# Performance work log

Measured on AMD Instinct MI355X. Metric: run time of the kernel, lower is better.

The kernel has to match this reference:

```python
import math
import jax, jax.numpy as jnp
from jax import lax

D_MODEL = 1024
BATCH = 1
SEQ = 16384
DEPTH = 2

GRID_W = 64
CTX_LEN = 256
HEAD_DIM = 64
MIX_WIDTH = D_MODEL
NA_WIDTH = MIX_WIDTH // 4
NA_HEADS = NA_WIDTH // HEAD_DIM
NA_WIN_ROWS = 8
NA_WIN_COLS = 16
SSD_WIDTH = MIX_WIDTH // 2
SSD_HEADDIM = 64
SSD_HEADS = SSD_WIDTH // SSD_HEADDIM
SSD_GROUPS = 2
SSD_HEADS_PER_GROUP = SSD_HEADS // SSD_GROUPS
SSD_STATE = 128
SSD_CONV = 5
SSD_CHUNK = 128
SSD_CONV_CH = SSD_WIDTH + 2 * SSD_GROUPS * SSD_STATE
GQA_WIDTH = MIX_WIDTH - NA_WIDTH - SSD_WIDTH
GQA_Q_HEADS = GQA_WIDTH // HEAD_DIM
GQA_KV_HEADS = GQA_Q_HEADS // 2
GQA_REP = GQA_Q_HEADS // GQA_KV_HEADS
Q_BLOCK = 128
ROPE_THETA = 10000.0
ROPE_PAIRS = HEAD_DIM // 4
NA_IN = 3 * NA_WIDTH
SSD_IN = SSD_WIDTH + SSD_CONV_CH + 2 * SSD_HEADS
GQA_IN = GQA_WIDTH + 2 * GQA_KV_HEADS * HEAD_DIM
IN_WIDTH = NA_IN + SSD_IN + GQA_IN
FFN_HIDDEN = -(-(8 * D_MODEL) // (3 * 256)) * 256
EPS = 1e-6


def rms_norm(x, w):
    xf = x.astype(jnp.float32)
    y = xf * lax.rsqrt(jnp.mean(xf * xf, axis=-1, keepdims=True) + EPS)
    return y.astype(x.dtype) * w


def axial_rope(x, rows, cols):
    freqs = ROPE_THETA ** (-jnp.arange(ROPE_PAIRS, dtype=jnp.float32) / ROPE_PAIRS)

    def rotate(xh, pos):
        ang = pos[:, None] * freqs[None, :]
        ang = jnp.concatenate([ang, ang], axis=-1)[None, :, None, :]
        cos = jnp.cos(ang).astype(xh.dtype)
        sin = jnp.sin(ang).astype(xh.dtype)
        x1, x2 = jnp.split(xh, 2, axis=-1)
        return xh * cos + jnp.concatenate([-x2, x1], axis=-1) * sin

    half = HEAD_DIM // 2
    return jnp.concatenate([rotate(x[..., :half], rows), rotate(x[..., half:], cols)], axis=-1)


def gqa_softmax_attention(q, k, v):
    s = jnp.einsum('bqgrd,bkgd->bgrqk', q, k) * (HEAD_DIM ** -0.5)
    p = jax.nn.softmax(s.astype(jnp.float32), axis=-1).astype(v.dtype)
    return jnp.einsum('bgrqk,bkgd->bqgrd', p, v)


def neighbourhood_attention(u, u_c, rpb, ctx_out):
    b, l, _ = u.shape
    lc = u_c.shape[1]
    rows = l // GRID_W
    wh = min(NA_WIN_ROWS, rows)
    q, k, v = [t.reshape(b, rows, GRID_W, NA_HEADS, HEAD_DIM) for t in jnp.split(u, 3, axis=-1)]
    qc, kc, vc = [t.reshape(b, lc, NA_HEADS, HEAD_DIM) for t in jnp.split(u_c, 3, axis=-1)]
    scale = HEAD_DIM ** -0.5
    r = jnp.arange(rows)
    col = jnp.arange(GRID_W)
    r_start = jnp.clip(r - wh // 2, 0, rows - wh)
    rows_idx = r_start[:, None] + jnp.arange(wh)[None, :]
    c_start = jnp.clip(col - NA_WIN_COLS // 2, 0, GRID_W - NA_WIN_COLS)
    in_win = (col[None, :] >= c_start[:, None]) & (col[None, :] < c_start[:, None] + NA_WIN_COLS)
    dr = rows_idx - r[:, None] + NA_WIN_ROWS - 1
    dc = jnp.clip(col[None, :] - col[:, None] + NA_WIN_COLS - 1, 0, 2 * NA_WIN_COLS - 2)
    bias = rpb[:, dr[:, None, :, None], dc[None, :, None, :]].transpose(1, 0, 2, 3, 4)
    kb = k[:, rows_idx]
    vb = v[:, rows_idx]
    s_win = jnp.einsum('brqhd,brswhd->brhqsw', q, kb) * scale + bias[None]
    s_win = jnp.where(in_win[:, None, :], s_win, -jnp.inf)
    s_ctx = jnp.einsum('brqhd,bkhd->brhqk', q, kc) * scale
    n_win = wh * GRID_W
    s = jnp.concatenate([s_win.reshape(b, rows, NA_HEADS, GRID_W, n_win), s_ctx], axis=-1)
    p = jax.nn.softmax(s.astype(jnp.float32), axis=-1).astype(v.dtype)
    p_win = p[..., :n_win].reshape(b, rows, NA_HEADS, GRID_W, wh, GRID_W)
    p_ctx = p[..., n_win:]
    y = jnp.einsum('brhqsw,brswhd->brqhd', p_win, vb) + jnp.einsum('brhqk,bkhd->brqhd', p_ctx, vc)
    y = y.reshape(b, l, NA_WIDTH)
    y_c = None
    if ctx_out:
        y_c = gqa_softmax_attention(qc[:, :, :, None, :], kc, vc).reshape(b, lc, NA_WIDTH)
    return y, y_c


def depthwise_conv(x, w, bias):
    y = lax.conv_general_dilated(x, w[:, None, :], window_strides=(1,),
                                 padding=[(SSD_CONV // 2, SSD_CONV // 2)],
                                 dimension_numbers=('NWC', 'WIO', 'NWC'),
                                 feature_group_count=x.shape[-1])
    return y + bias


def ssd_scan(xs, dt, a, bm, cm, h0):
    b, l, h, p = xs.shape
    n = bm.shape[-1]
    nc = l // SSD_CHUNK
    xr = (xs * dt[..., None]).reshape(b, nc, SSD_CHUNK, h, p)
    br = bm.reshape(b, nc, SSD_CHUNK, h, n)
    cr = cm.reshape(b, nc, SSD_CHUNK, h, n)
    a_cum = jnp.cumsum((dt * a).reshape(b, nc, SSD_CHUNK, h), axis=2)
    seg = a_cum[:, :, :, None, :] - a_cum[:, :, None, :, :]
    causal = jnp.tril(jnp.ones((SSD_CHUNK, SSD_CHUNK), dtype=bool))[None, None, :, :, None]
    decay = jnp.exp(jnp.where(causal, seg, -jnp.inf))
    g = jnp.einsum('bcthn,bcshn->bctsh', cr, br) * decay
    y_diag = jnp.einsum('bctsh,bcshp->bcthp', g, xr)
    to_end = jnp.exp(a_cum[:, :, -1:, :] - a_cum)
    chunk_states = jnp.einsum('bcsh,bcshn,bcshp->bchpn', to_end, br, xr)
    chunk_decay = jnp.exp(a_cum[:, :, -1, :])

    def step(h_prev, inp):
        dec, st = inp
        return dec[:, :, None, None] * h_prev + st, h_prev

    h_final, h_enter = lax.scan(step, h0, (chunk_decay.transpose(1, 0, 2),
                                           chunk_states.transpose(1, 0, 2, 3, 4)))
    h_enter = h_enter.transpose(1, 0, 2, 3, 4)
    y_off = jnp.einsum('bcthn,bcth,bchpn->bcthp', cr, jnp.exp(a_cum), h_enter)
    return (y_diag + y_off).reshape(b, l, h, p), h_final


def ssd_mixer(u, u_c, conv_w, conv_b, dt_bias, a_log, d_skip, norm_w, ctx_out):
    f32 = jnp.float32
    a = -jnp.exp(a_log.astype(f32))

    def prep(v):
        b, l, _ = v.shape
        z, xbc, dt_raw = jnp.split(v, [SSD_WIDTH, SSD_WIDTH + SSD_CONV_CH], axis=-1)
        xbc = jax.nn.silu(depthwise_conv(xbc, conv_w, conv_b))
        xs, bm, cm = jnp.split(xbc, [SSD_WIDTH, SSD_WIDTH + SSD_GROUPS * SSD_STATE], axis=-1)
        xs = xs.reshape(b, l, SSD_HEADS, SSD_HEADDIM).astype(f32)
        bm = jnp.repeat(bm.reshape(b, l, SSD_GROUPS, SSD_STATE), SSD_HEADS_PER_GROUP, axis=2).astype(f32)
        cm = jnp.repeat(cm.reshape(b, l, SSD_GROUPS, SSD_STATE), SSD_HEADS_PER_GROUP, axis=2).astype(f32)
        dt = jax.nn.softplus(dt_raw.reshape(b, l, 2, SSD_HEADS).astype(f32) + dt_bias.astype(f32))
        return z, xs, bm, cm, dt

    def flip(t):
        return jnp.flip(t, axis=1)

    z, xs, bm, cm, dt = prep(u)
    zc, xsc, bmc, cmc, dtc = prep(u_c)
    h0 = jnp.zeros((u.shape[0], SSD_HEADS, SSD_HEADDIM, SSD_STATE), f32)
    yc_f, hc_f = ssd_scan(xsc, dtc[:, :, 0], a[0], bmc, cmc, h0)
    yc_b, hc_b = ssd_scan(flip(xsc), flip(dtc[:, :, 1]), a[1], flip(bmc), flip(cmc), h0)
    y_f, _ = ssd_scan(xs, dt[:, :, 0], a[0], bm, cm, hc_f)
    y_b, _ = ssd_scan(flip(xs), flip(dt[:, :, 1]), a[1], flip(bm), flip(cm), hc_b)

    def finish(yf, yb_flipped, xsd, zz):
        y = yf + flip(yb_flipped) + d_skip.astype(f32)[:, None] * xsd
        y = y.reshape(zz.shape).astype(zz.dtype) * jax.nn.silu(zz)
        return rms_norm(y, norm_w)

    y = finish(y_f, y_b, xs, z)
    y_c = finish(yc_f, yc_b, xsc, zc) if ctx_out else None
    return y, y_c


def gqa_attention(u, u_c, q_norm_w, k_norm_w, ctx_out):
    b, l, _ = u.shape
    lc = u_c.shape[1]
    kv_w = GQA_KV_HEADS * HEAD_DIM

    def prep(v, n):
        q, k, vv = jnp.split(v, [GQA_WIDTH, GQA_WIDTH + kv_w], axis=-1)
        q = rms_norm(q.reshape(b, n, GQA_Q_HEADS, HEAD_DIM), q_norm_w)
        k = rms_norm(k.reshape(b, n, GQA_KV_HEADS, HEAD_DIM), k_norm_w)
        return q, k, vv.reshape(b, n, GQA_KV_HEADS, HEAD_DIM)

    q, k, v = prep(u, l)
    qc, kc, vc = prep(u_c, lc)
    t = jnp.arange(l)
    rows = (t // GRID_W).astype(jnp.float32)
    cols = (t % GRID_W).astype(jnp.float32)
    q = axial_rope(q, rows, cols)
    k = axial_rope(k, rows, cols)
    k_all = jnp.concatenate([k, kc], axis=1)
    v_all = jnp.concatenate([v, vc], axis=1)
    nb = l // Q_BLOCK
    qb = q.reshape(b, nb, Q_BLOCK, GQA_KV_HEADS, GQA_REP, HEAD_DIM).transpose(1, 0, 2, 3, 4, 5)
    o = lax.map(lambda qi: gqa_softmax_attention(qi, k_all, v_all), qb)
    y = o.transpose(1, 0, 2, 3, 4, 5).reshape(b, l, GQA_WIDTH)
    y_c = None
    if ctx_out:
        qcg = qc.reshape(b, lc, GQA_KV_HEADS, GQA_REP, HEAD_DIM)
        y_c = gqa_softmax_attention(qcg, kc, vc).reshape(b, lc, GQA_WIDTH)
    return y, y_c


def swiglu(h, w_gate, w_up, w_down):
    return (jax.nn.silu(h @ w_gate) * (h @ w_up)) @ w_down


def setup_inputs(seed: int = 0) -> dict:
    key = jax.random.key(seed)
    ks = jax.random.split(key, 26)
    f32 = jnp.float32
    L = DEPTH

    def nrm(k, shape, scale):
        return jax.random.normal(k, shape, f32) * scale

    dt0 = jnp.exp(jax.random.uniform(ks[12], (L, 2, SSD_HEADS), f32, math.log(1e-3), math.log(1e-1)))
    return {
        'x': nrm(ks[0], (BATCH, SEQ, D_MODEL), 1.0),
        'c': nrm(ks[1], (BATCH, D_MODEL), 1.0),
        'ctx': nrm(ks[2], (BATCH, CTX_LEN, D_MODEL), 1.0),
        'c_ctx': nrm(ks[3], (D_MODEL,), 1.0),
        'mod_w': nrm(ks[4], (L, D_MODEL, 6 * D_MODEL), 0.5 * D_MODEL ** -0.5),
        'mod_b': nrm(ks[5], (L, 6 * D_MODEL), 0.01),
        'norm_attn_w': 1.0 + nrm(ks[6], (L, D_MODEL), 0.05),
        'norm_ffn_w': 1.0 + nrm(ks[7], (L, D_MODEL), 0.05),
        'w_in': nrm(ks[8], (L, D_MODEL, IN_WIDTH), D_MODEL ** -0.5),
        'na_rpb': nrm(ks[9], (L, NA_HEADS, 2 * NA_WIN_ROWS - 1, 2 * NA_WIN_COLS - 1), 0.1),
        'ssd_conv_w': nrm(ks[10], (L, SSD_CONV, SSD_CONV_CH), SSD_CONV ** -0.5),
        'ssd_conv_b': nrm(ks[11], (L, SSD_CONV_CH), 0.01),
        'ssd_dt_bias': dt0 + jnp.log(-jnp.expm1(-dt0)),
        'ssd_a_log': jnp.log(jax.random.uniform(ks[13], (L, 2, SSD_HEADS), f32, 1.0, 16.0)),
        'ssd_d': 1.0 + nrm(ks[14], (L, SSD_HEADS), 0.05),
        'ssd_norm_w': 1.0 + nrm(ks[15], (L, SSD_WIDTH), 0.05),
# ... rest of the reference not shown
```

## Files before the change

kernel.hip:

```cpp
#include <hip/hip_runtime.h>
#include <hip/hip_cooperative_groups.h>
#include <cstdio>
#include <cstdint>
namespace cg = cooperative_groups;

#ifndef MULTI_LAUNCH
#define MULTI_LAUNCH 0
#endif

#define DI __device__ __forceinline__
typedef unsigned short bf16_t;
typedef short bf16x8 __attribute__((ext_vector_type(8)));
typedef short bf16x4 __attribute__((ext_vector_type(4)));
typedef float f32x16 __attribute__((ext_vector_type(16)));
typedef float f32x4 __attribute__((ext_vector_type(4)));
typedef float f32x2 __attribute__((ext_vector_type(2)));
typedef unsigned u32x4 __attribute__((ext_vector_type(4)));
typedef unsigned u32x2 __attribute__((ext_vector_type(2)));
typedef __bf16 bf16v2 __attribute__((ext_vector_type(2)));

#define MFMA32(a, b, c) __builtin_amdgcn_mfma_f32_32x32x16_bf16((a), (b), (c), 0, 0, 0)
#define MFMA16(a, b, c) __builtin_amdgcn_mfma_f32_16x16x32_bf16((a), (b), (c), 0, 0, 0)

constexpr int L_ = 16384, LC_ = 256, T_ = 16640, DM = 1024, NIN = 2832, NINP = 2944, FH = 2816, NCH = 130;
// ... 45 lines not shown
DI f32x16 zero16() { f32x16 z; for (int i = 0; i < 16; ++i) z[i] = 0.f; return z; }
template <int S> DI bf16x8 pack8(const f32x16& x) {
  u32x4 p;
  p[0] = pack2(x[8 * S + 0], x[8 * S + 1]); p[1] = pack2(x[8 * S + 2], x[8 * S + 3]);
  p[2] = pack2(x[8 * S + 4], x[8 * S + 5]); p[3] = pack2(x[8 * S + 6], x[8 * S + 7]);
  return __builtin_bit_cast(bf16x8, p);
}
DI bf16x8 cat44(u32x2 lo, u32x2 hi) { u32x4 p = {lo[0], lo[1], hi[0], hi[1]}; return __builtin_bit_cast(bf16x8, p); }
DI float shx(float v, int mask, int lane) { return __int_as_float(__builtin_amdgcn_ds_bpermute((lane ^ mask) << 2, __float_as_int(v))); }
DI float wave_sum(float v, int lane) {
#pragma unroll
  for (int o = 32; o > 0; o >>= 1) v += shx(v, o, lane);
  return v;
}

DI void mod_item(int tix, const Params& p, int it, char* smem) {
  const int tid = tix, layer = it / 96, cg64 = it % 96, col = tid & 63, kq = tid >> 6;
  const float* W = p.mod_w + (size_t)layer * DM * 6144 + cg64 * 64 + col;
  float* sc = (float*)smem;
  float* red = sc + 2048;
  __syncthreads();
  for (int i = tid; i < 1024; i += NT) { sc[i] = siluf(p.c[i]); sc[1024 + i] = siluf(p.c_ctx[i]); }
  __syncthreads();
  float a0 = 0.f, a1 = 0.f;
#pragma unroll 1
  for (int k0 = kq * 256; k0 < kq * 256 + 256; k0 += 16) {
    float w[16];
#pragma unroll
    for (int j = 0; j < 16; ++j) w[j] = W[(size_t)(k0 + j) * 6144];
#pragma unroll
    for (int j = 0; j < 16; ++j) { a0 += sc[k0 + j] * w[j]; a1 += sc[1024 + k0 + j] * w[j]; }
  }
  red[(0 * 4 + kq) * 64 + col] = a0; red[(1 * 4 + kq) * 64 + col] = a1;
  __syncthreads();
  if (tid < 128) {
    const int src = tid >> 6;
    float s = red[(src * 4 + 0) * 64 + col] + red[(src * 4 + 1) * 64 + col] + red[(src * 4 + 2) * 64 + col] + red[(src * 4 + 3) * 64 + col];
    s += p.mod_b[layer * 6144 + cg64 * 64 + col];
    float* MOD = (float*)(p.ws + OFF_MOD);
    MOD[(layer * 2 + src) * 6144 + cg64 * 64 + col] = s;
  }
}
DI void rope_item(int tix, const Params& p, int it) {
  const int e = it * NT + tix;
  const int pos = e >> 4, j = e & 15;
  const double freq = exp2(-(double)j * (13.287712379549449 / 16.0));
  double rv = (double)pos * freq * 0.15915494309189535;
  rv -= floor(rv);
  const float fr = (float)rv;
  f32x2* R = (f32x2*)(p.ws + OFF_ROPE);
  f32x2 cs = {__builtin_amdgcn_cosf(fr), __builtin_amdgcn_sinf(fr)};
  R[e] = cs;
}

DI void wconv_tile(int tix, const float* __restrict__ src0, const float* __restrict__ src1, int ldsrc, int ncols_valid, bf16_t* __restrict__ dst, int K,
                   int nt, int kt, int mode, char* smem) {
  float* tile = (float*)smem;
  const int tid = tix, cn = tid & 63, rq = tid >> 6;
  __syncthreads();
  for (int i = 0; i < 16; ++i) {
    const int k = i * 4 + rq;
    float v;
    if (mode == 0) { const int n = nt * 64 + cn; v = (n < ncols_valid) ? src0[(size_t)(kt * 64 + k) * ldsrc + n] : 0.f; }
    else { const int unit = nt * 32 + (cn & 31); v = ((cn >> 5) ? src1 : src0)[(size_t)(kt * 64 + k) * ldsrc + unit]; }
    tile[k * 65 + cn] = v;
  }
  __syncthreads();
  for (int i = 0; i < 16; ++i) {
    const int n = i * 4 + rq, k = cn;
    dst[(size_t)(nt * 64 + n) * K + kt * 64 + k] = f2bf(tile[k * 65 + n]);
  }
}
constexpr int WC_IN = 46 * 16, WC_OUT = 16 * 16, WC_GU = 88 * 16, WC_D = 16 * 44, WC_TOTAL = WC_IN + WC_OUT + WC_GU + WC_D;
DI void wconv_item(int tix, const Params& p, int layer, int it, char* smem) {
  if (it < WC_IN) { wconv_tile(tix, p.w_in + (size_t)layer * DM * NIN, nullptr, NIN, NIN, (bf16_t*)(p.ws + OFF_WIN), DM, it / 16, it % 16, 0, smem); return; }
  it -= WC_IN;
  if (it < WC_OUT) { wconv_tile(tix, p.w_out + (size_t)layer * DM * DM, nullptr, DM, DM, (bf16_t*)(p.ws + OFF_WOUT), DM, it / 16, it % 16, 0, smem); return; }
  it -= WC_OUT;
  if (it < WC_GU) { wconv_tile(tix, p.w_gate + (size_t)layer * DM * FH, p.w_up + (size_t)layer * DM * FH, FH, FH, (bf16_t*)(p.ws + OFF_WGU), DM, it / 16, it % 16, 1, smem); return; }
  it -= WC_GU;
  wconv_tile(tix, p.w_down + (size_t)layer * FH * DM, nullptr, DM, DM, (bf16_t*)(p.ws + OFF_WD), FH, it / 44, it % 44, 0, smem);
}

DI void norm_rows(int tix0, const Params& p, int layer, int which, int bid, int nb, int nitems) {
  int tix = tix0; asm volatile("" : "+v"(tix));
  const int lane = tix & 63, wid = tix >> 6;
  const float* MOD = (const float*)(p.ws + OFF_MOD);
  const float* XC = (const float*)(p.ws + OFF_XC);
  bf16_t* A1 = (bf16_t*)(p.ws + OFF_A1);
  const bool from_in = (layer == 0 && which == 0);
  const float* lat_base = from_in ? p.x : p.out;
  const float* ctx_base = (from_in ? p.ctx : XC) - (size_t)L_ * DM;
  auto rowsrc = [&](int row) -> const float* { return (row < L_ ? lat_base : ctx_base) + (size_t)row * DM; };
  f32x4 vc[2][4], vn[2][4];
  auto ld = [&](int it, f32x4 (&v)[2][4]) {
#pragma unroll
    for (int rr = 0; rr < 2; ++rr) {
      const float* src = rowsrc(it * 8 + wid * 2 + rr);
#pragma unroll
      for (int i = 0; i < 4; ++i) v[rr][i] = *(const f32x4*)(src + i * 256 + lane * 4);
    }
  };
  int it = bid;
  if (it < nitems) ld(it, vc);
  for (; it < nitems; it += nb) {
    const bool more = it + nb < nitems;
    if (more) ld(it + nb, vn);
    __builtin_amdgcn_sched_barrier(0);
#pragma unroll
    for (int rr = 0; rr < 2; ++rr) {
      const int row = it * 8 + wid * 2 + rr;
      float ss = 0.f;
#pragma unroll
      for (int i = 0; i < 4; ++i) ss += vc[rr][i][0] * vc[rr][i][0] + vc[rr][i][1] * vc[rr][i][1] + vc[rr][i][2] * vc[rr][i][2] + vc[rr][i][3] * vc[rr][i][3];
      ss = wave_sum(ss, lane);
      const float rstd = rsqrtf(ss * (1.f / DM) + EPSF);
      if (which == 2) {
        float* dst = p.out + (size_t)row * DM;
#pragma unroll
        for (int i = 0; i < 4; ++i) {
          const f32x4 w = *(const f32x4*)(p.final_norm_w + i * 256 + lane * 4);
          f32x4 o; for (int j = 0; j < 4; ++j) o[j] = vc[rr][i][j] * rstd * w[j];
          *(f32x4*)(dst + i * 256 + lane * 4) = o;
        }
      } else {
        const float* nw = (which == 0 ? p.norm_attn_w : p.norm_ffn_w) + layer * DM;
        const float* md = MOD + (layer * 2 + (row >= L_ ? 1 : 0)) * 6144 + (which == 0 ? 0 : 3 * DM);
#pragma unroll
        for (int i = 0; i < 4; ++i) {
          const int c = i * 256 + lane * 4;
          const f32x4 w = *(const f32x4*)(nw + c), sh = *(const f32x4*)(md + c), sc = *(const f32x4*)(md + DM + c);
          float o[4]; for (int j = 0; j < 4; ++j) o[j] = vc[rr][i][j] * rstd * w[j] * (1.f + sc[j]) + sh[j];
          u32x2 pk = {pack2(o[0], o[1]), pack2(o[2], o[3])};
          *(u32x2*)(A1 + (size_t)row * DM + c) = pk;
        }
      }
    }
    if (more) {
#pragma unroll
      for (int rr = 0; rr < 2; ++rr)
#pragma unroll
        for (int i = 0; i < 4; ++i) vc[rr][i] = vn[rr][i];
    }
  }
}

template <bool SCALE_A, bool NOLOAD = false, class Epi>
DI void gemm_tile(int tix, const float* __restrict__ SSQ, const bf16_t* __restrict__ A, int lda, const bf16_t* __restrict__ Bt, int ldb, int K, int m0, int n0, char* smem, const Epi& epi, int kbeg = 0) {
  const int tid = tix, lane = tid & 63, wid = tid >> 6, wr = wid >> 1, wc = wid & 1, fr = lane & 15, fq = lane >> 4;
  bf16_t* sbuf = (bf16_t*)smem;
  constexpr int STG = 2 * 128 * 72;
  f32x4 acc[4][4];
#pragma unroll
  for (int mi = 0; mi < 4; ++mi)
#pragma unroll
    for (int ni = 0; ni < 4; ++ni) acc[mi][ni] = (f32x4){0.f, 0.f, 0.f, 0.f};
  const int lrow = tid >> 3, lcol = (tid & 7) * 8;
  const bf16_t* ga = A + (size_t)(m0 + lrow) * lda + lcol + kbeg;
  const bf16_t* gb = Bt + (size_t)(n0 + lrow) * ldb + lcol + kbeg;
  float rs[4] = {1.f, 1.f, 1.f, 1.f};
  if (SCALE_A) {
#pragma unroll
    for (int i = 0; i < 4; ++i) rs[i] = rsqrtf(SSQ[m0 + lrow + 32 * i] * (1.f / 512.f) + EPSF);
  }
  u32x4 ra[4], rb[4];
  auto gload = [&](int k0) {
#pragma unroll
    for (int i = 0; i < 4; ++i) { ra[i] = *(const u32x4*)(ga + (size_t)(32 * i) * lda + k0); rb[i] = *(const u32x4*)(gb + (size_t)(32 * i) * ldb + k0); }
  };
  auto lstore = [&](int stage, int k0) {
    if (SCALE_A && kbeg + k0 >= 256 && kbeg + k0 < 768) {
#pragma unroll
      for (int i = 0; i < 4; ++i)
#pragma unroll
        for (int q = 0; q < 4; ++q) ra[i][q] = pack2(bflo(ra[i][q]) * rs[i], bfhi(ra[i][q]) * rs[i]);
    }
    bf16_t* sA = sbuf + stage * STG; bf16_t* sB = sA + 128 * 72;
#pragma unroll
    for (int i = 0; i < 4; ++i) { *(u32x4*)(sA + (lrow + 32 * i) * 72 + lcol) = ra[i]; *(u32x4*)(sB + (lrow + 32 * i) * 72 + lcol) = rb[i]; }
  };
  const int nk = K >> 6;
  gload(0);
  __syncthreads();
  lstore(0, 0);
  if (nk > 1) gload(64);
  __syncthreads();
  for (int kt = 0; kt < nk; ++kt) {
    const int cur = kt & 1;
    if (kt + 1 < nk) lstore(cur ^ 1, (kt + 1) * 64);
    if (!NOLOAD && kt + 2 < nk) gload((kt + 2) * 64);
    __builtin_amdgcn_sched_barrier(0);
    const bf16_t* sA = sbuf + cur * STG + (64 * wr + fr) * 72 + 8 * fq;
    const bf16_t* sB = sbuf + cur * STG + 128 * 72 + (64 * wc + fr) * 72 + 8 * fq;
#pragma unroll
    for (int ks = 0; ks < 2; ++ks) {
      bf16x8 a[4], b[4];
#pragma unroll
      for (int i = 0; i < 4; ++i) { a[i] = *(const bf16x8*)(sA + 16 * i * 72 + 32 * ks); b[i] = *(const bf16x8*)(sB + 16 * i * 72 + 32 * ks); }
#pragma unroll
      for (int mi = 0; mi < 4; ++mi)
#pragma unroll
        for (int ni = 0; ni < 4; ++ni) acc[mi][ni] = MFMA16(b[ni], a[mi], acc[mi][ni]);
    }
    __syncthreads();
  }
  epi(acc, m0 + 64 * wr, n0 + 64 * wc, fr, fq);
}

struct EpiInProj {
  bf16_t* U; float* DTRAW;
  DI void operator()(const f32x4 (&acc)[4][4], int mrow, int ncol, int fr, int fq) const {
#pragma unroll
    for (int mi = 0; mi < 4; ++mi) {
      const int row = mrow + 16 * mi + fr;
#pragma unroll
      for (int ni = 0; ni < 4; ++ni) {
        const int col = ncol + 16 * ni + 4 * fq;
        if (col < NIN) {
          u32x2 pk = {pack2(acc[mi][ni][0], acc[mi][ni][1]), pack2(acc[mi][ni][2], acc[mi][ni][3])};
          *(u32x2*)(U + (size_t)row * NIN + col) = pk;
          if (col >= 2304 && col < 2320) *(f32x4*)(DTRAW + row * 16 + col - 2304) = acc[mi][ni];
        }
      }
    }
  }
// ... 636 lines not shown
    const bf16_t* xb0 = XBT + (size_t)(h * 64 + r) * 128 + 32 * stl + 4 * hh;
#pragma unroll
    for (int q = 0; q < 4; ++q) { xa[q] = *(const u32x2*)(xb0 + 8 * q); xa[4 + q] = *(const u32x2*)(xb0 + 32 * 128 + 8 * q); }
  };
  ldB(0, bfc, xac);
  __syncthreads();
#pragma unroll
  for (int i = 0; i < 2; ++i) { *(f32x4*)(sAc + 4 * (tid + NT * i)) = fa[i]; *(f32x4*)(sDt + 4 * (tid + NT * i)) = fd[i]; }
  __syncthreads();
  const float acf_t = sAc[tl * 16 + h], acb_t = sAc[tl * 16 + 8 + h];
  const float Dh = p.ssd_d[layer * 8 + h];
  f32x16 y[2]; y[0] = zero16(); y[1] = zero16();
  u32x2 zz[8];
#pragma unroll
  for (int stl = 0; stl < 4; ++stl) {
    if (stl < 3) ldB(stl + 1, bfn, xan);
    else {
#pragma unroll
      for (int q = 0; q < 8; ++q) zz[q] = *(const u32x2*)(U + trow * NIN + 768 + h * 64 + 32 * (q >> 2) + 8 * (q & 3) + 4 * hh);
    }
    __builtin_amdgcn_sched_barrier(0);
    f32x16 gt = zero16();
#pragma unroll
    for (int kk = 0; kk < 8; ++kk) gt = MFMA32(bfc[kk], cf[kk], gt);
    f32x16 pt;
#pragma unroll
    for (int reg = 0; reg < 16; ++reg) {
      const int s = 32 * stl + crow(reg, hh);
      float f = 0.f;
      if (s <= tl) f += __expf(acf_t - sAc[s * 16 + h]) * sDt[s * 16 + h];
      if (s >= tl) f += __expf(acb_t - sAc[s * 16 + 8 + h]) * sDt[s * 16 + 8 + h];
      pt[reg] = gt[reg] * f + (s == tl ? Dh : 0.f);
    }
    const bf16x8 p0 = pack8<0>(pt), p1 = pack8<1>(pt);
    y[0] = MFMA32(cat44(xac[0], xac[1]), p0, y[0]); y[0] = MFMA32(cat44(xac[2], xac[3]), p1, y[0]);
    y[1] = MFMA32(cat44(xac[4], xac[5]), p0, y[1]); y[1] = MFMA32(cat44(xac[6], xac[7]), p1, y[1]);
    if (stl < 3) {
#pragma unroll
      for (int kk = 0; kk < 8; ++kk) bfc[kk] = bfn[kk];
#pragma unroll
      for (int q = 0; q < 8; ++q) xac[q] = xan[q];
    }
  }
#pragma unroll
  for (int d = 0; d < 2; ++d) {
    const bf16_t* Hb = ST + ((size_t)(d * 8 + h) * NCH + gc) * 8192;
    bf16x8 hf[2][8];
#pragma unroll
    for (int mt = 0; mt < 2; ++mt)
#pragma unroll
      for (int kk = 0; kk < 8; ++kk) hf[mt][kk] = *(const bf16x8*)(Hb + (size_t)(32 * mt + r) * 128 + 16 * kk + 8 * hh);
    f32x16 a2[2]; a2[0] = zero16(); a2[1] = zero16();
#pragma unroll
    for (int kk = 0; kk < 8; ++kk) { a2[0] = MFMA32(hf[0][kk], cf[kk], a2[0]); a2[1] = MFMA32(hf[1][kk], cf[kk], a2[1]); }
    const float e = __expf(d ? acb_t : acf_t);
#pragma unroll
    for (int mt = 0; mt < 2; ++mt)
#pragma unroll
      for (int reg = 0; reg < 16; ++reg) y[mt][reg] += e * a2[mt][reg];
  }
  float ssq = 0.f;
#pragma unroll
  for (int mt = 0; mt < 2; ++mt)
#pragma unroll
    for (int q4 = 0; q4 < 4; ++q4) {
      const int p0 = 32 * mt + 8 * q4 + 4 * hh;
      const u32x2 z2 = zz[4 * mt + q4];
      const f32x4 nw = *(const f32x4*)(p.ssd_norm_w + layer * 512 + h * 64 + p0);
      float zv[4] = {bflo(z2[0]), bfhi(z2[0]), bflo(z2[1]), bfhi(z2[1])};
      float o[4];
#pragma unroll
      for (int j = 0; j < 4; ++j) {
        const float yy = y[mt][4 * q4 + j] * siluf(zv[j]);
        ssq += yy * yy;
        o[j] = yy * nw[j];
      }
      u32x2 pk = {pack2(o[0], o[1]), pack2(o[2], o[3])};
      *(u32x2*)(Y + trow * DM + 256 + h * 64 + p0) = pk;
    }
  ssq += shx(ssq, 32, lane);
  if (hh == 0 && do_atomic) atomicAdd(SSQ + trow, ssq);
}

enum { PH_INIT = 0, PH_NORM1, PH_INPROJ, PH_PREP, PH_MIX1, PH_SCAN, PH_S3, PH_OUTPROJ, PH_NORM2, PH_FFN1, PH_FFN2, PH_FINAL };

DI void run_phase(const Params& p, int ph, int layer, int bid, int nb, char* smem, bool last_rep = true) {
  int tix = threadIdx.x;
  asm volatile("" : "+v"(tix));
  const bool ctx_out = layer < 1;
  const float* MOD = (const float*)(p.ws + OFF_MOD);
  switch (ph) {
    case PH_INIT: {
      const int total = 192 + 16 + 64 + WC_TOTAL;
      for (int it = bid; it < total; it += nb) {
        int tx = tix; asm volatile("" : "+v"(tx));
        if (it < 192) mod_item(tx, p, it, smem);
        else if (it < 208) rope_item(tx, p, it - 192);
        else if (it < 272) {
          const f32x4* src = (const f32x4*)(p.ctx + (size_t)(it - 208) * 4096); f32x4* dst = (f32x4*)((float*)(p.ws + OFF_XC) + (size_t)(it - 208) * 4096);
#pragma unroll
          for (int i = 0; i < 4; ++i) dst[tx + NT * i] = src[tx + NT * i];
        }
        else wconv_item(tx, p, 0, it - 272, smem);
      }
    } break;
    case PH_NORM1: {
      norm_rows(tix, p, layer, 0, bid, nb, T_ / 8);
      if (layer > 0) {
        const int total = T_ / 8 + WC_TOTAL;
        int first = bid + ((T_ / 8 - bid + nb - 1) / nb) * nb;
        for (int it = first; it < total; it += nb) {
          int tx = tix; asm volatile("" : "+v"(tx));
          wconv_item(tx, p, layer, it - T_ / 8, smem);
        }
      }
    } break;
    case PH_INPROJ: {
      Epi256InProj epi{(bf16_t*)(p.ws + OFF_U), (float*)(p.ws + OFF_DTRAW)};
      const int total = 65 * 23;
      for (int it = bid; it < total; it += nb) {
        int tx = tix; asm volatile("" : "+v"(tx));
#ifdef PROBE_NOLOAD
        if (!last_rep) gemm_tile256<false, true>(tx, nullptr, (const bf16_t*)(p.ws + OFF_A1), DM, (const bf16_t*)(p.ws + OFF_WIN), DM, DM, (it / 23) * 256, (it % 23) * 128, smem, epi); else
#endif
        gemm_tile256<false>(tx, nullptr, (const bf16_t*)(p.ws + OFF_A1), DM, (const bf16_t*)(p.ws + OFF_WIN), DM, DM, (it / 23) * 256, (it % 23) * 128, smem, epi);
      }
    } break;
    case PH_PREP: {
      const int n0 = 260 * 4, n1 = n0 + NCH, n2 = n1 + 780, n3 = n2 + 260 + 130;
      for (int it = bid; it < n3; it += nb) {
        int tx = tix; asm volatile("" : "+v"(tx));
        if (it < n0) conv_item(tx, p, layer, it);
        else if (it < n1) dt_item(tx, p, layer, it - n0, smem);
        else if (it < n2) qk_item(tx, p, layer, it - n1);
        else vtr_item(tx, p, it - n2);
      }
    } break;
    case PH_MIX1: {
      const int nctx = ctx_out ? 8 : 0;
      const int n0 = 512, n1 = n0 + nctx, n2 = n1 + 512, n3 = n2 + nctx, n4 = n3 + NCH * 8;
      const int nround = (n4 + nb - 1) / nb;
      for (int kk = 0; kk < nround; ++kk) {
        const int k = (bid >= (nb >> 1)) ? ((kk + 1 == nround) ? 0 : kk + 1) : kk;
        const int it = bid + k * nb;
        if (it >= n4) continue;
        int tx = tix; asm volatile("" : "+v"(tx));
        if (it < n0) gqa_item(tx, p, ((it & 3) + 4 * (it >> 3)) * 64, (it >> 2) & 1, 0, 260, smem);
        else if (it < n1) { const int j = it - n0; gqa_item(tx, p, L_ + (j >> 1) * 64, j & 1, 256, 260, smem); }
        else if (it < n2) { const int j = it - n1; na_item(tx, p, layer, j >> 1, j & 1, false, smem); }
        else if (it < n3) { const int j = it - n2; na_item(tx, p, layer, j >> 1, j & 1, true, smem); }
        else { const int j = it - n3; ssd_s1_item(tx, p, j >> 3, j & 7, smem); }
      }
    } break;
    case PH_SCAN: {
      for (int it = bid; it < 256; it += nb) ssd_scan_item(tix, p, it);
    } break;
    case PH_S3: {
      const int total = (ctx_out ? NCH : 128) * 8;
      for (int it = bid; it < total; it += nb) {
        int tx = tix; asm volatile("" : "+v"(tx));
        ssd_s3_item(tx, p, layer, it >> 3, (it >> 1) & 3, it & 1, smem, last_rep);
      }
    } break;
    case PH_OUTPROJ: {
      EpiResid epi{layer == 0 ? p.x : p.out, (const float*)(p.ws + OFF_XC), p.out, (float*)(p.ws + OFF_XC),
                   MOD + (layer * 2 + 0) * 6144 + 2 * DM, MOD + (layer * 2 + 1) * 6144 + 2 * DM};
      EpiCtxAtomic epc{(float*)(p.ws + OFF_XC), MOD + (layer * 2 + 1) * 6144 + 2 * DM};
      const int nsplit = ctx_out ? 64 : 0;
      const int total = nsplit + 128 * 8;
      for (int it = bid; it < total; it += nb) {
        int tx = tix; asm volatile("" : "+v"(tx));
        if (it < nsplit) { const int tile = it >> 2, kq = it & 3;
          gemm_tile<true>(tx, (const float*)(p.ws + OFF_SSQ), (const bf16_t*)(p.ws + OFF_A1), DM, (const bf16_t*)(p.ws + OFF_WOUT), DM, DM / 4, L_ + (tile >> 3) * 128, (tile & 7) * 128, smem, epc, kq * (DM / 4));
        } else { const int j = it - nsplit;
          gemm_tile<true>(tx, (const float*)(p.ws + OFF_SSQ), (const bf16_t*)(p.ws + OFF_A1), DM, (const bf16_t*)(p.ws + OFF_WOUT), DM, DM, (j / 8) * 128, (j % 8) * 128, smem, epi);
        }
      }
    } break;
    case PH_NORM2: {
      norm_rows(tix, p, layer, 1, bid, nb, (ctx_out ? T_ : L_) / 8);
    } break;
    case PH_FFN1: {
      Epi256SwiGLU epi{(bf16_t*)(p.ws + OFF_U)};
      const int total = (ctx_out ? 65 : 64) * 44;
      for (int it = bid; it < total; it += nb) {
        int tx = tix; asm volatile("" : "+v"(tx));
#ifdef PROBE_NOLOAD
        if (!last_rep) gemm_tile256<false, true>(tx, nullptr, (const bf16_t*)(p.ws + OFF_A1), DM, (const bf16_t*)(p.ws + OFF_WGU), DM, DM, (it / 44) * 256, (it % 44) * 128, smem, epi); else
#endif
        gemm_tile256<false>(tx, nullptr, (const bf16_t*)(p.ws + OFF_A1), DM, (const bf16_t*)(p.ws + OFF_WGU), DM, DM, (it / 44) * 256, (it % 44) * 128, smem, epi);
      }
    } break;
    case PH_FFN2: {
      Epi256Resid epi{p.out, p.out, MOD + (layer * 2 + 0) * 6144 + 5 * DM};
      Epi256CtxAtomic epc{(float*)(p.ws + OFF_XC), MOD + (layer * 2 + 1) * 6144 + 5 * DM};
      const int nsplit = ctx_out ? 32 : 0;
      const int total = nsplit + 64 * 8;
      for (int it = bid; it < total; it += nb) {
        int tx = tix; asm volatile("" : "+v"(tx));
        if (it < nsplit) { const int tile = it >> 2, kq = it & 3;
          gemm_tile256<false>(tx, nullptr, (const bf16_t*)(p.ws + OFF_U), FH, (const bf16_t*)(p.ws + OFF_WD), FH, FH / 4, L_, tile * 128, smem, epc, kq * (FH / 4));
        } else { const int j = it - nsplit;
          gemm_tile256<false>(tx, nullptr, (const bf16_t*)(p.ws + OFF_U), FH, (const bf16_t*)(p.ws + OFF_WD), FH, FH, (j / 8) * 256, (j % 8) * 128, smem, epi);
        }
      }
    } break;
    case PH_FINAL: {
      norm_rows(tix, p, 1, 2, bid, nb, L_ / 8);
    } break;
  }
}

#define XB_TMO      128
#define XB_XCNT(j)  (256  + 64 * (j))
#define XB_XSUB(j)  (1280 + 64 * (j))
#define XB_XGEN(j)  (2304 + 64 * (j))
#define XB_TOP      3328
#define XB_TOPGEN   3392
#define XB_SPIN_CAP (1u << 22)
DI unsigned xb_ld(unsigned* p) { return __hip_atomic_load(p, __ATOMIC_RELAXED, __HIP_MEMORY_SCOPE_AGENT); }
DI unsigned xb_add(unsigned* p, unsigned v) { return __hip_atomic_fetch_add(p, v, __ATOMIC_RELAXED, __HIP_MEMORY_SCOPE_AGENT); }
DI unsigned xb_xcc_id() { return (unsigned)__builtin_amdgcn_s_getreg((3 << 11) | 20) & 0xFu; }
#define XB_SPIN(cond, bar) do { unsigned _sp = 0; while (cond) { __builtin_amdgcn_s_sleep(1); \
    if ((++_sp & 255u) == 0u) { if (xb_ld(&(bar)[XB_TMO])) break; if (_sp > XB_SPIN_CAP) { atomicAdd(&(bar)[XB_TMO], 1u); break; } } } } while (0)
DI void xb_complete(unsigned* bar, unsigned x, unsigned G, unsigned& nloc, unsigned& nx) {
  unsigned sum, cnt, mine, sp = 0u;
  for (;;) {
    sum = 0u; cnt = 0u; mine = 0u;
#pragma unroll
    for (unsigned j = 0; j < 16; ++j) { const unsigned c = xb_ld(&bar[XB_XCNT(j)]); sum += c; cnt += (c > 0u) ? 1u : 0u; mine = (j == x) ? c : mine; }
    if (sum == G) break;
    __builtin_amdgcn_s_sleep(1);
    if ((++sp & 255u) == 0u) { if (xb_ld(&bar[XB_TMO])) break; if (sp > XB_SPIN_CAP) { atomicAdd(&bar[XB_TMO], 1u); break; } }
  }
  nloc = mine > 0u ? mine : 1u; nx = cnt > 0u ? cnt : 1u;
}
DI void grid_barrier(unsigned* bar, volatile unsigned* st, unsigned x, unsigned G) {
  asm volatile("s_waitcnt vmcnt(0)" ::: "memory");
  __syncthreads();
  if (threadIdx.x == 0) {
    __builtin_amdgcn_s_waitcnt(0);
    unsigned nloc = st[0], nx = st[1];
    if (nloc == 0u) { xb_complete(bar, x, G, nloc, nx); st[0] = nloc; st[1] = nx; }
    const unsigned old = xb_add(&bar[XB_XSUB(x)], 1u);
    const unsigned gen = old / nloc;
    if (old + 1u == (gen + 1u) * nloc) {
      __builtin_amdgcn_fence(__ATOMIC_RELEASE, "agent");
      asm volatile("s_waitcnt vmcnt(0)" ::: "memory");
      const unsigned og = xb_add(&bar[XB_TOP], 1u);
      const unsigned tg = og / nx;
      if (og + 1u == (tg + 1u) * nx) xb_add(&bar[XB_TOPGEN], 1u);
      else XB_SPIN(xb_ld(&bar[XB_TOPGEN]) == tg, bar);
      __builtin_amdgcn_fence(__ATOMIC_ACQUIRE, "agent");
      xb_add(&bar[XB_XGEN(x)], 1u);
      asm volatile("s_waitcnt vmcnt(0)" ::: "memory");
    } else {
      XB_SPIN(xb_ld(&bar[XB_XGEN(x)]) == gen, bar);
      __builtin_amdgcn_fence(__ATOMIC_ACQUIRE, "agent");
      asm volatile("s_waitcnt vmcnt(0)" ::: "memory");
    }
  }
  __syncthreads();
}

#if MULTI_LAUNCH
extern __shared__ __attribute__((aligned(16))) char smem[];
template <int PH> __global__ void __launch_bounds__(NT, 2) phase_kernel(Params p, int layer) {
  run_phase(p, PH, layer, blockIdx.x, gridDim.x, smem);
}
template <int PH> static void launch_phase(const Params& p, int layer, hipStream_t stream) {
  (void)hipFuncSetAttribute((const void*)phase_kernel<PH>, hipFuncAttributeMaxDynamicSharedMemorySize, SMEM_BYTES);
  phase_kernel<PH><<<1024, NT, SMEM_BYTES, stream>>>(p, layer);
}
#else
extern __shared__ __attribute__((aligned(16))) char smem[];
__global__ void __launch_bounds__(NT, 2) mega_kernel(Params p) {
  cg::grid_group grid = cg::this_grid();
  const int bid = blockIdx.x, nb = gridDim.x;
  unsigned* bar = (unsigned*)(p.ws + OFF_BAR);
  volatile unsigned* st = (volatile unsigned*)(smem + SMEM_BYTES);
  if (threadIdx.x == 0) { st[0] = 0u; st[1] = 0u; }
  const unsigned xcc = xb_xcc_id();
  if (threadIdx.x == 0) (void)xb_add(&bar[XB_XCNT(xcc)], 1u);
  if (p.ws == nullptr) grid.sync();
  run_phase(p, PH_INIT, 0, bid, nb, smem);
  grid_barrier(bar, st, xcc, (unsigned)nb);
  for (int layer = 0; layer < 2; ++layer) {
    for (int ph = PH_NORM1; ph <= PH_FFN2; ++ph) {
#ifdef DUP_MASK
      const int reps = 1 + ((DUP_MASK >> ph) & 1);
#else
// ... 51 lines not shown
```

Before: 2.611 ms.

## Swizzle GEMM tile order per XCD and simplify norm row loop

Adds a tile swizzle that maps consecutive work items round-robined across the eight XCDs onto contiguous, group-of-eight M-tile blocks, applied to the in-projection, out-projection, FFN1 and FFN2 GEMMs. The aim is better L2 reuse of A and B tiles within each XCD. It also replaces the software-pipelined norm_rows loop, which prefetched the next item, with a simple per-item norm_item function, and merges the norm and weight-conversion work of NORM1 into one loop. Dropping the prefetch may expose load latency in the norm phases.

After: 2.558 ms. -2.0%, faster.

```diff
diff --git a/kernel.hip b/kernel.hip
--- a/kernel.hip
+++ b/kernel.hip
@@ -151,65 +151,48 @@
   wconv_tile(tix, p.w_down + (size_t)layer * FH * DM, nullptr, DM, DM, (bf16_t*)(p.ws + OFF_WD), FH, it / 44, it % 44, 0, smem);
 }
 
-DI void norm_rows(int tix0, const Params& p, int layer, int which, int bid, int nb, int nitems) {
-  int tix = tix0; asm volatile("" : "+v"(tix));
+DI void norm_item(int tix, const Params& p, int layer, int which, int it) {
   const int lane = tix & 63, wid = tix >> 6;
   const float* MOD = (const float*)(p.ws + OFF_MOD);
   const float* XC = (const float*)(p.ws + OFF_XC);
   bf16_t* A1 = (bf16_t*)(p.ws + OFF_A1);
-  const bool from_in = (layer == 0 && which == 0);
-  const float* lat_base = from_in ? p.x : p.out;
-  const float* ctx_base = (from_in ? p.ctx : XC) - (size_t)L_ * DM;
-  auto rowsrc = [&](int row) -> const float* { return (row < L_ ? lat_base : ctx_base) + (size_t)row * DM; };
-  f32x4 vc[2][4], vn[2][4];
-  auto ld = [&](int it, f32x4 (&v)[2][4]) {
-#pragma unroll
-    for (int rr = 0; rr < 2; ++rr) {
-      const float* src = rowsrc(it * 8 + wid * 2 + rr);
-#pragma unroll
-      for (int i = 0; i < 4; ++i) v[rr][i] = *(const f32x4*)(src + i * 256 + lane * 4);
-    }
-  };
-  int it = bid;
-  if (it < nitems) ld(it, vc);
-  for (; it < nitems; it += nb) {
-    const bool more = it + nb < nitems;
-    if (more) ld(it + nb, vn);
-    __builtin_amdgcn_sched_barrier(0);
-#pragma unroll
-    for (int rr = 0; rr < 2; ++rr) {
-      const int row = it * 8 + wid * 2 + rr;
-      float ss = 0.f;
-#pragma unroll
-      for (int i = 0; i < 4; ++i) ss += vc[rr][i][0] * vc[rr][i][0] + vc[rr][i][1] * vc[rr][i][1] + vc[rr][i][2] * vc[rr][i][2] + vc[rr][i][3] * vc[rr][i][3];
-      ss = wave_sum(ss, lane);
-      const float rstd = rsqrtf(ss * (1.f / DM) + EPSF);
-      if (which == 2) {
-        float* dst = p.out + (size_t)row * DM;
-#pragma unroll
-        for (int i = 0; i < 4; ++i) {
-          const f32x4 w = *(const f32x4*)(p.final_norm_w + i * 256 + lane * 4);
-          f32x4 o; for (int j = 0; j < 4; ++j) o[j] = vc[rr][i][j] * rstd * w[j];
-          *(f32x4*)(dst + i * 256 + lane * 4) = o;
-        }
-      } else {
-        const float* nw = (which == 0 ? p.norm_attn_w : p.norm_ffn_w) + layer * DM;
-        const float* md = MOD + (layer * 2 + (row >= L_ ? 1 : 0)) * 6144 + (which == 0 ? 0 : 3 * DM);
-#pragma unroll
-        for (int i = 0; i < 4; ++i) {
-          const int c = i * 256 + lane * 4;
-          const f32x4 w = *(const f32x4*)(nw + c), sh = *(const f32x4*)(md + c), sc = *(const f32x4*)(md + DM + c);
-          float o[4]; for (int j = 0; j < 4; ++j) o[j] = vc[rr][i][j] * rstd * w[j] * (1.f + sc[j]) + sh[j];
-          u32x2 pk = {pack2(o[0], o[1]), pack2(o[2], o[3])};
-          *(u32x2*)(A1 + (size_t)row * DM + c) = pk;
-        }
-      }
-    }
-    if (more) {
-#pragma unroll
-      for (int rr = 0; rr < 2; ++rr)
-#pragma unroll
-        for (int i = 0; i < 4; ++i) vc[rr][i] = vn[rr][i];
+  f32x4 v[2][4];
+#pragma unroll
+  for (int rr = 0; rr < 2; ++rr) {
+    const int row = it * 8 + wid * 2 + rr;
+    const float* src;
+    if (row < L_) src = ((layer == 0 && which == 0) ? p.x : p.out) + (size_t)row * DM;
+    else src = ((layer == 0 && which == 0) ? p.ctx : XC) + (size_t)(row - L_) * DM;
+#pragma unroll
+    for (int i = 0; i < 4; ++i) v[rr][i] = *(const f32x4*)(src + i * 256 + lane * 4);
+  }
+#pragma unroll
+  for (int rr = 0; rr < 2; ++rr) {
+    const int row = it * 8 + wid * 2 + rr;
+    float ss = 0.f;
+#pragma unroll
+    for (int i = 0; i < 4; ++i) ss += v[rr][i][0] * v[rr][i][0] + v[rr][i][1] * v[rr][i][1] + v[rr][i][2] * v[rr][i][2] + v[rr][i][3] * v[rr][i][3];
+    ss = wave_sum(ss, lane);
+    const float rstd = rsqrtf(ss * (1.f / DM) + EPSF);
+    if (which == 2) {
+      float* dst = p.out + (size_t)row * DM;
+#pragma unroll
+      for (int i = 0; i < 4; ++i) {
+        const f32x4 w = *(const f32x4*)(p.final_norm_w + i * 256 + lane * 4);
+        f32x4 o; for (int j = 0; j < 4; ++j) o[j] = v[rr][i][j] * rstd * w[j];
+        *(f32x4*)(dst + i * 256 + lane * 4) = o;
+      }
+    } else {
+      const float* nw = (which == 0 ? p.norm_attn_w : p.norm_ffn_w) + layer * DM;
+      const float* md = MOD + (layer * 2 + (row >= L_ ? 1 : 0)) * 6144 + (which == 0 ? 0 : 3 * DM);
+#pragma unroll
+      for (int i = 0; i < 4; ++i) {
+        const int c = i * 256 + lane * 4;
+        const f32x4 w = *(const f32x4*)(nw + c), sh = *(const f32x4*)(md + c), sc = *(const f32x4*)(md + DM + c);
+        float o[4]; for (int j = 0; j < 4; ++j) o[j] = v[rr][i][j] * rstd * w[j] * (1.f + sc[j]) + sh[j];
+        u32x2 pk = {pack2(o[0], o[1]), pack2(o[2], o[3])};
+        *(u32x2*)(A1 + (size_t)row * DM + c) = pk;
+      }
     }
   }
 }
@@ -1012,6 +995,14 @@
   if (hh == 0 && do_atomic) atomicAdd(SSQ + trow, ssq);
 }
 
+DI void tile_swz(int it, int nM, int nN, int& pm, int& pn) {
+  constexpr int NX = 8, WGM = 8;
+  const int total = nM * nN, q = total / NX, rr = total % NX, xcd = it % NX, off = it / NX;
+  const int wgid = (xcd < rr ? xcd * (q + 1) : rr * (q + 1) + (xcd - rr) * q) + off;
+  const int nig = WGM * nN, gid = wgid / nig, fm = gid * WGM, gsz = min(nM - fm, WGM);
+  pm = fm + (wgid % nig) % gsz; pn = (wgid % nig) / gsz;
+}
+
 enum { PH_INIT = 0, PH_NORM1, PH_INPROJ, PH_PREP, PH_MIX1, PH_SCAN, PH_S3, PH_OUTPROJ, PH_NORM2, PH_FFN1, PH_FFN2, PH_FINAL };
 
 DI void run_phase(const Params& p, int ph, int layer, int bid, int nb, char* smem, bool last_rep = true) {
@@ -1035,14 +1026,11 @@
       }
     } break;
     case PH_NORM1: {
-      norm_rows(tix, p, layer, 0, bid, nb, T_ / 8);
-      if (layer > 0) {
-        const int total = T_ / 8 + WC_TOTAL;
-        int first = bid + ((T_ / 8 - bid + nb - 1) / nb) * nb;
-        for (int it = first; it < total; it += nb) {
-          int tx = tix; asm volatile("" : "+v"(tx));
-          wconv_item(tx, p, layer, it - T_ / 8, smem);
-        }
+      const int total = T_ / 8 + (layer > 0 ? WC_TOTAL : 0);
+      for (int it = bid; it < total; it += nb) {
+        int tx = tix; asm volatile("" : "+v"(tx));
+        if (it < T_ / 8) norm_item(tx, p, layer, 0, it);
+        else wconv_item(tx, p, layer, it - T_ / 8, smem);
       }
     } break;
     case PH_INPROJ: {
@@ -1053,7 +1041,8 @@
 #ifdef PROBE_NOLOAD
         if (!last_rep) gemm_tile256<false, true>(tx, nullptr, (const bf16_t*)(p.ws + OFF_A1), DM, (const bf16_t*)(p.ws + OFF_WIN), DM, DM, (it / 23) * 256, (it % 23) * 128, smem, epi); else
 #endif
-        gemm_tile256<false>(tx, nullptr, (const bf16_t*)(p.ws + OFF_A1), DM, (const bf16_t*)(p.ws + OFF_WIN), DM, DM, (it / 23) * 256, (it % 23) * 128, smem, epi);
+        { int pm, pn; tile_swz(it, 65, 23, pm, pn);
+          gemm_tile256<false>(tx, nullptr, (const bf16_t*)(p.ws + OFF_A1), DM, (const bf16_t*)(p.ws + OFF_WIN), DM, DM, pm * 256, pn * 128, smem, epi); }
       }
     } break;
     case PH_PREP: {
@@ -1102,13 +1091,14 @@
         int tx = tix; asm volatile("" : "+v"(tx));
         if (it < nsplit) { const int tile = it >> 2, kq = it & 3;
           gemm_tile<true>(tx, (const float*)(p.ws + OFF_SSQ), (const bf16_t*)(p.ws + OFF_A1), DM, (const bf16_t*)(p.ws + OFF_WOUT), DM, DM / 4, L_ + (tile >> 3) * 128, (tile & 7) * 128, smem, epc, kq * (DM / 4));
-        } else { const int j = it - nsplit;
-          gemm_tile<true>(tx, (const float*)(p.ws + OFF_SSQ), (const bf16_t*)(p.ws + OFF_A1), DM, (const bf16_t*)(p.ws + OFF_WOUT), DM, DM, (j / 8) * 128, (j % 8) * 128, smem, epi);
+        } else { const int j = it - nsplit; int pm, pn; tile_swz(j, 128, 8, pm, pn);
+          gemm_tile<true>(tx, (const float*)(p.ws + OFF_SSQ), (const bf16_t*)(p.ws + OFF_A1), DM, (const bf16_t*)(p.ws + OFF_WOUT), DM, DM, pm * 128, pn * 128, smem, epi);
         }
       }
     } break;
     case PH_NORM2: {
-      norm_rows(tix, p, layer, 1, bid, nb, (ctx_out ? T_ : L_) / 8);
+      const int total = (ctx_out ? T_ : L_) / 8;
+      for (int it = bid; it < total; it += nb) norm_item(tix, p, layer, 1, it);
     } break;
     case PH_FFN1: {
       Epi256SwiGLU epi{(bf16_t*)(p.ws + OFF_U)};
@@ -1118,7 +1108,8 @@
 #ifdef PROBE_NOLOAD
         if (!last_rep) gemm_tile256<false, true>(tx, nullptr, (const bf16_t*)(p.ws + OFF_A1), DM, (const bf16_t*)(p.ws + OFF_WGU), DM, DM, (it / 44) * 256, (it % 44) * 128, smem, epi); else
 #endif
-        gemm_tile256<false>(tx, nullptr, (const bf16_t*)(p.ws + OFF_A1), DM, (const bf16_t*)(p.ws + OFF_WGU), DM, DM, (it / 44) * 256, (it % 44) * 128, smem, epi);
+        { int pm, pn; tile_swz(it, ctx_out ? 65 : 64, 44, pm, pn);
+          gemm_tile256<false>(tx, nullptr, (const bf16_t*)(p.ws + OFF_A1), DM, (const bf16_t*)(p.ws + OFF_WGU), DM, DM, pm * 256, pn * 128, smem, epi); }
       }
     } break;
     case PH_FFN2: {
@@ -1130,13 +1121,13 @@
         int tx = tix; asm volatile("" : "+v"(tx));
         if (it < nsplit) { const int tile = it >> 2, kq = it & 3;
           gemm_tile256<false>(tx, nullptr, (const bf16_t*)(p.ws + OFF_U), FH, (const bf16_t*)(p.ws + OFF_WD), FH, FH / 4, L_, tile * 128, smem, epc, kq * (FH / 4));
-        } else { const int j = it - nsplit;
-          gemm_tile256<false>(tx, nullptr, (const bf16_t*)(p.ws + OFF_U), FH, (const bf16_t*)(p.ws + OFF_WD), FH, FH, (j / 8) * 256, (j % 8) * 128, smem, epi);
+        } else { const int j = it - nsplit; int pm, pn; tile_swz(j, 64, 8, pm, pn);
+          gemm_tile256<false>(tx, nullptr, (const bf16_t*)(p.ws + OFF_U), FH, (const bf16_t*)(p.ws + OFF_WD), FH, FH, pm * 256, pn * 128, smem, epi);
         }
       }
     } break;
     case PH_FINAL: {
-      norm_rows(tix, p, 1, 2, bid, nb, L_ / 8);
+      for (int it = bid; it < L_ / 8; it += nb) norm_item(tix, p, 1, 2, it);
     } break;
   }
 }
```
